# Optimization experiments

Measured on AMD Instinct MI355X. Metric: run time of the kernel, lower is better.

The kernel has to match this reference:

```python
"""One inference step of a 1-layer hybrid streaming encoder (parallel head groups).

Each layer (post-norm, DeepNorm residual scaling):
  proj = x @ w_in + b_in, with the columns split into
    conformer-conv group : GLU value a, GLU gate b            (2 x CONV_WIDTH)
    HGRN2 group          : q, forget logits f, input i, gate g (4 x HG_WIDTH)
  conv branch : u = a*sigmoid(b) -> causal depthwise conv (width 31) -> LayerNorm(channels) -> swish
  HGRN2 branch: f = lb + (1-lb)*sigmoid(f_logits), k = 1-f, q = swish(q), v = i;
                S_t = diag(f_t) S_{t-1} + k_t v_t^T, o_t = S_t^T q_t  (per head, chunkwise form)
                o -> RMSNorm(head dim) * swish(g)
  h = LayerNorm(alpha*x + concat(conv, hgrn) @ w_out)
  y = LayerNorm(alpha*h + SwiGLU(h))

Inputs:
  x_prompt   (BATCH, SEQ, D_MODEL)          first SEQ frames of new streams (positions 0..SEQ-1)
  x_sample   (DEC_BATCH, DEC_SEQ, D_MODEL)  next frames of running streams (positions PAST_LEN..)
  cache_conv (DEPTH, DEC_BATCH, CONV_KERNEL-1, CONV_WIDTH)   last 30 GLU rows before the depthwise conv
  state_hgrn (DEPTH, DEC_BATCH, HG_HEADS, HG_HEAD_DIM, HG_HEAD_DIM)  HGRN2 matrix state
  weights stacked with a leading DEPTH axis (lower bounds: DEPTH+1 slots).
Returns the tuple
  (y_prompt        (BATCH, SEQ, D_MODEL),
   y_sample        (DEC_BATCH, DEC_SEQ, D_MODEL),
   new_conv_prompt (DEPTH, BATCH, CONV_KERNEL-1, CONV_WIDTH),
   new_hgrn_prompt (DEPTH, BATCH, HG_HEADS, HG_HEAD_DIM, HG_HEAD_DIM),
   new_conv_sample (DEPTH, DEC_BATCH, CONV_KERNEL-1, CONV_WIDTH),
   new_hgrn_sample (DEPTH, DEC_BATCH, HG_HEADS, HG_HEAD_DIM, HG_HEAD_DIM))
"""
import jax, jax.numpy as jnp
from jax import lax

D_MODEL = 2048
BATCH = 4
SEQ = 2048
DEPTH = 1
DEC_BATCH = 32
DEC_SEQ = 16

CHUNK = 64
MIX_WIDTH = D_MODEL
CONV_WIDTH = MIX_WIDTH // 2
CONV_KERNEL = 31
CONV_STATE = CONV_KERNEL - 1
HG_WIDTH = MIX_WIDTH - CONV_WIDTH
HG_HEAD_DIM = 128
HG_HEADS = HG_WIDTH // HG_HEAD_DIM
HG_BLOCK = CHUNK // 4
D_FF = ((8 * D_MODEL + 767) // 768) * 256
IN_COLS = 2 * CONV_WIDTH + 4 * HG_WIDTH
SPLITS = [CONV_WIDTH, 2 * CONV_WIDTH, 2 * CONV_WIDTH + HG_WIDTH,
          2 * CONV_WIDTH + 2 * HG_WIDTH, 2 * CONV_WIDTH + 3 * HG_WIDTH]
ALPHA = (2.0 * DEPTH) ** 0.25
BETA = (8.0 * DEPTH) ** -0.25
LN_EPS = 1e-5


def layer_norm(x, g, b):
    xf = x.astype(jnp.float32)
    mu = jnp.mean(xf, -1, keepdims=True)
    var = jnp.mean(jnp.square(xf - mu), -1, keepdims=True)
    return ((xf - mu) * lax.rsqrt(var + LN_EPS) * g.astype(jnp.float32)
            + b.astype(jnp.float32)).astype(x.dtype)


def rms_norm(x, g):
    xf = x.astype(jnp.float32)
    return xf * lax.rsqrt(jnp.mean(jnp.square(xf), -1, keepdims=True) + LN_EPS) * g.astype(jnp.float32)


def conv_mixer(a, gate, hist, w_dw, b_dw, n_g, n_b):
    u = a * jax.nn.sigmoid(gate)
    u_ext = jnp.concatenate([hist.astype(u.dtype), u], axis=1)
    h = lax.conv_general_dilated(
        u_ext, w_dw[:, None, :].astype(u.dtype), window_strides=(1,), padding='VALID',
        dimension_numbers=('NWC', 'WIO', 'NWC'), feature_group_count=u.shape[-1])
    h = h + b_dw
    h = jax.nn.silu(layer_norm(h, n_g, n_b))
    return h, u_ext[:, -CONV_STATE:]


def hgrn2_block(S0, q, k, v, logf):
    L = q.shape[2]
    lc = jnp.cumsum(logf, axis=2)
    causal = jnp.tril(jnp.ones((L, L), dtype=bool))
    diff = lc[:, :, :, None, :] - lc[:, :, None, :, :]
    decay = jnp.exp(jnp.where(causal[None, None, :, :, None], diff, -jnp.inf))
    scores = jnp.einsum('bhtk,bhsk,bhtsk->bhts', q, k, decay)
    o = (jnp.einsum('bhts,bhsv->bhtv', scores, v)
         + jnp.einsum('bhtk,bhkv->bhtv', q * jnp.exp(lc), S0))
    lc_last = lc[:, :, -1:, :]
    k_to_end = k * jnp.exp(lc_last - lc)
    S1 = jnp.exp(lc_last[:, :, 0, :])[..., None] * S0 + jnp.einsum('bhsk,bhsv->bhkv', k_to_end, v)
    return S1, o


def hgrn2_scan(S0, q, k, v, logf):
    B, H, T, _ = q.shape
    n = T // HG_BLOCK

    def to_blocks(z):
        return jnp.moveaxis(z.reshape(B, H, n, HG_BLOCK, z.shape[-1]), 2, 0)

    def step(S, blk):
        return hgrn2_block(S, blk[0], blk[1], blk[2], blk[3])

    S_fin, o = lax.scan(step, S0, (to_blocks(q), to_blocks(k), to_blocks(v), to_blocks(logf)))
    o = jnp.moveaxis(o, 0, 2).reshape(B, H, T, HG_HEAD_DIM)
    return S_fin, o


def hgrn2_mixer(q_raw, f_raw, i_raw, g_raw, S0, lb, norm_g, seq_fn):
    B, T, _ = q_raw.shape

    def heads(z):
        return z.astype(jnp.float32).reshape(B, T, HG_HEADS, HG_HEAD_DIM).transpose(0, 2, 1, 3)

    f = lb + (1.0 - lb) * jax.nn.sigmoid(f_raw.astype(jnp.float32))
    f = heads(f)
    q = jax.nn.silu(heads(q_raw))
    S1, o = seq_fn(S0.astype(jnp.float32), q, 1.0 - f, heads(i_raw), jnp.log(f))
    o = rms_norm(o, norm_g)
    o = o.transpose(0, 2, 1, 3).reshape(B, T, HG_WIDTH) * jax.nn.silu(g_raw.astype(jnp.float32))
    return o.astype(q_raw.dtype), S1


def encoder_layer(x, conv_hist, hg_state, seq_fn, w_in, b_in, w_dw, b_dw, cn_g, cn_b, lb,
                  hg_norm_g, w_out, ln1_g, ln1_b, w_gate, w_up, w_down, ln2_g, ln2_b):
    proj = x @ w_in + b_in
    a, gate, q_raw, f_raw, i_raw, g_raw = jnp.split(proj, SPLITS, axis=-1)
    conv_out, conv_new = conv_mixer(a, gate, conv_hist, w_dw, b_dw, cn_g, cn_b)
    hg_out, hg_new = hgrn2_mixer(q_raw, f_raw, i_raw, g_raw, hg_state, lb, hg_norm_g, seq_fn)
    mixed = jnp.concatenate([conv_out, hg_out], axis=-1) @ w_out
    h = layer_norm(ALPHA * x + mixed, ln1_g, ln1_b)
    ffn = (jax.nn.silu(h @ w_gate) * (h @ w_up)) @ w_down
    y = layer_norm(ALPHA * h + ffn, ln2_g, ln2_b)
    return y, conv_new, hg_new


def setup_inputs(seed: int = 0) -> dict:
    key = jax.random.key(seed)
    ks = jax.random.split(key, 24)
    nrm = lambda k, s, sc: jax.random.normal(k, s, jnp.float32) * sc
    return {
        "x_prompt": nrm(ks[0], (BATCH, SEQ, D_MODEL), 1.0),
        "x_sample": nrm(ks[1], (DEC_BATCH, DEC_SEQ, D_MODEL), 1.0),
        "cache_conv": nrm(ks[2], (DEPTH, DEC_BATCH, CONV_STATE, CONV_WIDTH), 0.5),
        "state_hgrn": nrm(ks[3], (DEPTH, DEC_BATCH, HG_HEADS, HG_HEAD_DIM, HG_HEAD_DIM), 0.5),
        "w_in": nrm(ks[4], (DEPTH, D_MODEL, IN_COLS), D_MODEL ** -0.5),
        "b_in": nrm(ks[5], (DEPTH, IN_COLS), 0.02),
        "w_dw": nrm(ks[6], (DEPTH, CONV_KERNEL, CONV_WIDTH), CONV_KERNEL ** -0.5),
        "b_dw": nrm(ks[7], (DEPTH, CONV_WIDTH), 0.02),
        "conv_norm_g": 1.0 + nrm(ks[8], (DEPTH, CONV_WIDTH), 0.02),
        "conv_norm_b": nrm(ks[9], (DEPTH, CONV_WIDTH), 0.02),
        "hg_lower_bounds": nrm(ks[10], (DEPTH + 1, HG_WIDTH), 0.5),
        "hg_norm_g": 1.0 + nrm(ks[11], (DEPTH, HG_HEAD_DIM), 0.02),
        "w_out": nrm(ks[12], (DEPTH, MIX_WIDTH, D_MODEL), BETA * MIX_WIDTH ** -0.5),
        "ln1_g": 1.0 + nrm(ks[13], (DEPTH, D_MODEL), 0.02),
        "ln1_b": nrm(ks[14], (DEPTH, D_MODEL), 0.02),
        "w_gate": nrm(ks[15], (DEPTH, D_MODEL, D_FF), D_MODEL ** -0.5),
        "w_up": nrm(ks[16], (DEPTH, D_MODEL, D_FF), D_MODEL ** -0.5),
        "w_down": nrm(ks[17], (DEPTH, D_FF, D_MODEL), BETA * D_FF ** -0.5),
        "ln2_g": 1.0 + nrm(ks[18], (DEPTH, D_MODEL), 0.02),
        "ln2_b": nrm(ks[19], (DEPTH, D_MODEL), 0.02),
    }


def reference(x_prompt, x_sample, cache_conv, state_hgrn, w_in, b_in, w_dw, b_dw, conv_norm_g,
              conv_norm_b, hg_lower_bounds, hg_norm_g, w_out, ln1_g, ln1_b, w_gate, w_up, w_down,
              ln2_g, ln2_b):
    lb_all = jnp.cumsum(jax.nn.softmax(hg_lower_bounds.astype(jnp.float32), axis=0), axis=0)
    yp, ys = x_prompt, x_sample
    conv_p, hg_p, conv_s, hg_s = [], [], [], []
    for l in range(DEPTH):
        params = (w_in[l], b_in[l], w_dw[l], b_dw[l], conv_norm_g[l], conv_norm_b[l], lb_all[l],
                  hg_norm_g[l], w_out[l], ln1_g[l], ln1_b[l], w_gate[l], w_up[l], w_down[l],
                  ln2_g[l], ln2_b[l])
        hist0 = jnp.zeros((yp.shape[0], CONV_STATE, CONV_WIDTH), yp.dtype)
        S0 = jnp.zeros((yp.shape[0], HG_HEADS, HG_HEAD_DIM, HG_HEAD_DIM), jnp.float32)
        yp, cp, sp = encoder_layer(yp, hist0, S0, hgrn2_scan, *params)
        ys, cs, ss = encoder_layer(ys, cache_conv[l], state_hgrn[l], hgrn2_block, *params)
        conv_p.append(cp)
        hg_p.append(sp.astype(x_prompt.dtype))
        conv_s.append(cs.astype(cache_conv.dtype))
        hg_s.append(ss.astype(state_hgrn.dtype))
    return (yp, ys, jnp.stack(conv_p), jnp.stack(hg_p), jnp.stack(conv_s), jnp.stack(hg_s))
```

## Files before the change

### kernel.hip

```cpp
#include <hip/hip_runtime.h>
#include <hip/hip_cooperative_groups.h>
#include <cstdio>
#include <cstdint>
namespace cg = cooperative_groups;

#ifndef MK_ONE_LAUNCH
#define MK_ONE_LAUNCH 1
#endif

namespace pg8 {
#define PG8_LAS __attribute__((address_space(3)))
typedef unsigned short bf16_t;
typedef short bf16x8 __attribute__((ext_vector_type(8)));
typedef float f32x4 __attribute__((ext_vector_type(4)));
typedef unsigned u32x4 __attribute__((ext_vector_type(4)));
typedef unsigned u32x2 __attribute__((ext_vector_type(2)));
constexpr int BM = 256, BK = 64, HALF = 128, HTB = HALF * BK * 2, STAGE_BYTES = 8 * HTB, NXCD = 8, WGM = 8;

__host__ __device__ __forceinline__ int lds_byte(int r, int c) { const int st = (r >> 4) * 2 + (c >> 5), rr = r & 15, cc = c & 31, ob = rr * 64 + cc * 2; return st * 1024 + (ob ^ (((ob >> 9) & 1) << 5)); }
__host__ __device__ __forceinline__ void stage_rc(int b, int& R, int& C) { const int st = b / 1024, sb = b % 1024, swz = sb ^ (((sb >> 9) & 1) << 5); R = (st >> 1) * 16 + swz / 64; C = (st & 1) * 32 + (swz % 64) / 2; }
__host__ __device__ __forceinline__ int perm32(int rho) { const int n = rho >> 4, i = rho & 15; return 8 * (i >> 2) + 4 * n + (i & 3); }

struct Unit { int pm, pn, kt0, nkt, ks; };
struct Gemm { const bf16_t* A; const bf16_t* Bt; int M, N, K; };
// ... 224 lines not shown
            PG8_LDB(B0, 1, 0); PG8_SCHED; PG8_LDA(At, 1, 0); PG8_STAGE(PG8_SA(0, 1), a2 + hstep, voffA);
            PG8_WAIT_L(8); PG8_BAR; PG8_WAIT_L(0); PG8_MMA(0, 0, At, B0); PG8_BAR; PG8_SCHED;
            PG8_LDB(B1, 1, 1); PG8_STAGE(PG8_SB(1, 0), b3, voffB);
            PG8_BAR; PG8_WAIT_L(0); PG8_MMA(0, 1, At, B1); PG8_BAR;
            PG8_LDA(At, 1, 1); PG8_STAGE(PG8_SA(1, 0), a3, voffA);
            PG8_BAR; PG8_WAIT_L(0); PG8_MMA(1, 0, At, B0); PG8_BAR; PG8_SCHED;
            PG8_STAGE(PG8_SB(1, 1), b3 + hstep, voffB);
            PG8_WAIT_V(6); PG8_BAR; PG8_MMA(1, 1, At, B1); PG8_BAR;
            }
        }
        if constexpr (ALIGN_EPI) { if (wr == 0) PG8_BAR; }
        if constexpr (!Epi::AFTER_DRAIN) { E(acc, cur, wr, wc, fr, fq); S.done(cur); }
        if (!has_next) break;
#pragma unroll
        for (int a = 0; a < 2; ++a)
#pragma unroll
            for (int b = 0; b < 2; ++b)
#pragma unroll
                for (int m = 0; m < 4; ++m)
#pragma unroll
                    for (int n = 0; n < 2; ++n) acc[a][b][m][n] = (f32x4){0.f, 0.f, 0.f, 0.f};
        cur = nxt; cA = nA; cB = nB; ++ui;
        if constexpr (ALIGN_EPI) { if (wr == 1) PG8_BAR; }
    }
    PG8_WAIT_V(0);
    if constexpr (!ALIGN_EPI) { if (wr == 0) PG8_BAR; }
    PG8_BAR;
#undef PG8_SA
#undef PG8_SB
#undef PG8_STAGE
#undef PG8_LDA
#undef PG8_LDB
#undef PG8_MMA
#undef PG8_WAIT_V
#undef PG8_WAIT_L
#undef PG8_BAR
#undef PG8_SCHED
}
}

constexpr int D = 2048, MP = 8192, MS = 512, M = MP + MS, CW = 1024, NH = 8, HD = 128, FF = 5632, NIN = 6144;
constexpr float LN_EPS = 1e-5f;
constexpr float ALPHA = 1.189207115002721f;
constexpr int NWAVES = 8;
constexpr int LDS_BYTES = 147456;
constexpr int N_PHASES = 10;

constexpr size_t MiB = 1u << 20;
constexpr size_t WS_LB = 64 * 1024, WS_BIASP = 128 * 1024;
constexpr size_t WS_WIN = 1 * MiB, WS_WOUT = 25 * MiB, WS_WGU = 33 * MiB, WS_WDN = 77 * MiB;
constexpr size_t WS_XB = 99 * MiB, WS_MIX = 133 * MiB;
constexpr size_t WS_U = 167 * MiB, WS_Q = 184 * MiB, WS_I = 201 * MiB, WS_G = 218 * MiB, WS_F = 235 * MiB, WS_END = 269 * MiB;
constexpr size_t WS_ACT = 167 * MiB;
constexpr int SPLIT5 = 8, SPLIT8 = 11;
constexpr size_t WS_PB5 = 167 * MiB;
constexpr size_t WS_PB8 = 99 * MiB;
static_assert(WS_PB8 + (size_t)SPLIT8 * 512 * 2048 * 4 <= 167 * MiB && (32 % SPLIT5) == 0 && (88 % SPLIT8) == 0 && (32 / SPLIT5) % 2 == 0 && (88 / SPLIT8) % 2 == 0 && 32 / SPLIT5 >= 4 && 88 / SPLIT8 >= 4, "split-K layout");
static_assert(WS_ACT + (size_t)M * FF * 2 <= WS_END, "act overlay");
constexpr size_t O_Y = 0, O_NCP = (size_t)M * D, O_NHP = O_NCP + 4 * 30 * 1024, O_NCS = O_NHP + 4 * 8 * 128 * 128, O_NHS = O_NCS + 32 * 30 * 1024;
constexpr size_t O_ST = 0, O_DC = (size_t)1024 * 16384;

#define LAS __attribute__((address_space(3)))
typedef unsigned short bf16;
typedef float f32x4 __attribute__((ext_vector_type(4)));
typedef float f32x2 __attribute__((ext_vector_type(2)));
typedef unsigned v4u __attribute__((ext_vector_type(4)));
typedef unsigned v2u __attribute__((ext_vector_type(2)));
typedef float f32x16 __attribute__((ext_vector_type(16)));
typedef unsigned u32x8 __attribute__((ext_vector_type(8)));
#define CAS __attribute__((address_space(4)))
#define LDS_WAIT() asm volatile("s_waitcnt lgkmcnt(0)" ::: "memory")

__device__ __forceinline__ unsigned f2bf(float f) { unsigned u = __builtin_bit_cast(unsigned, f); return (u + 0x7fffu + ((u >> 16) & 1u)) >> 16; }
__device__ __forceinline__ unsigned pk2(float lo, float hi) { return f2bf(lo) | (f2bf(hi) << 16); }
__device__ __forceinline__ float bf2f(unsigned short b) { return __uint_as_float((unsigned)b << 16); }
__device__ __forceinline__ float sigm(float x) { return __builtin_amdgcn_rcpf(1.0f + __expf(-x)); }
__device__ __forceinline__ float wave_sum(float v) {
#pragma unroll
    for (int o = 1; o < 64; o <<= 1) v += __shfl_xor(v, o);
    return v;
}

__device__ __forceinline__ void transpose_item(const float* W, int K, int N, bf16* WT, int k0, int n0, int dst_row0, LAS float* scr, int lane) {
#pragma unroll 8
    for (int i = 0; i < 32; ++i) { const int kk = 2 * i + (lane >> 5); scr[kk * 33 + (lane & 31)] = W[(size_t)(k0 + kk) * N + n0 + (lane & 31)]; }
    LDS_WAIT(); asm volatile("" ::: "memory");
    const int c = lane & 7;
#pragma unroll
    for (int j = 0; j < 4; ++j) { const int n = (lane >> 3) + 8 * j; const LAS float* s = scr + (8 * c) * 33 + n;
        v4u o; o.x = pk2(s[0 * 33], s[1 * 33]); o.y = pk2(s[2 * 33], s[3 * 33]); o.z = pk2(s[4 * 33], s[5 * 33]); o.w = pk2(s[6 * 33], s[7 * 33]);
        *(v4u*)(WT + (size_t)(dst_row0 + n) * K + k0 + 8 * c) = o; }
    LDS_WAIT(); asm volatile("" ::: "memory");
}

__device__ __forceinline__ void ln_row(const float* src, const float* part, int npart, size_t pstride, float alpha, float* dstf, bf16* dstb, const float* g, const float* b, int lane) {
    const f32x4* xr = (const f32x4*)src + lane;
    f32x4 v[8]; float s = 0.f;
#pragma unroll
    for (int j = 0; j < 8; ++j) v[j] = xr[64 * j];
    if (npart > 0) {
#pragma unroll
        for (int j = 0; j < 8; ++j) v[j] = v[j] * alpha;
        for (int p = 0; p < npart; ++p) { const f32x4* pr = (const f32x4*)(part + (size_t)p * pstride) + lane;
#pragma unroll
            for (int j = 0; j < 8; ++j) v[j] += pr[64 * j]; }
    }
#pragma unroll
    for (int j = 0; j < 8; ++j) s += (v[j].x + v[j].y) + (v[j].z + v[j].w);
    const float mean = wave_sum(s) * (1.f / D); float s2 = 0.f;
#pragma unroll
    for (int j = 0; j < 8; ++j) { v[j] = v[j] - mean; s2 += (v[j].x * v[j].x + v[j].y * v[j].y) + (v[j].z * v[j].z + v[j].w * v[j].w); }
    const float rstd = 1.f / sqrtf(wave_sum(s2) * (1.f / D) + LN_EPS);
#pragma unroll
    for (int j = 0; j < 8; ++j) {
        const f32x4 gg = ((const f32x4*)g)[lane + 64 * j], bb = ((const f32x4*)b)[lane + 64 * j];
        const f32x4 o = v[j] * rstd * gg + bb;
        if (dstf) ((f32x4*)dstf)[lane + 64 * j] = o;
        if (dstb) { v2u w; w.x = pk2(o.x, o.y); w.y = pk2(o.z, o.w); ((v2u*)dstb)[lane + 64 * j] = w; }
    }
}

#define XB_TMO      128
#define XB_XCNT(j)  (256  + 64 * (j))
#define XB_XSUB(j)  (1280 + 64 * (j))
#define XB_XGEN(j)  (2304 + 64 * (j))
#define XB_TOP      3328
#define XB_TOPGEN   3392
#define XCD_BAR_WORDS 3456
#define XB_SPIN_CAP (1u << 18)
__device__ __forceinline__ unsigned xb_ld(unsigned* p)              { return __hip_atomic_load(p, __ATOMIC_RELAXED, __HIP_MEMORY_SCOPE_AGENT); }
__device__ __forceinline__ unsigned xb_add(unsigned* p, unsigned v) { return __hip_atomic_fetch_add(p, v, __ATOMIC_RELAXED, __HIP_MEMORY_SCOPE_AGENT); }
__device__ __forceinline__ unsigned xb_xcc_id() { return (unsigned)__builtin_amdgcn_s_getreg((3 << 11) | 20) & 0xFu; }
#define XB_SPIN(cond, bar) do { unsigned _sp = 0; while (cond) { __builtin_amdgcn_s_sleep(1); \
    if ((++_sp & 255u) == 0u) { if (xb_ld(&(bar)[XB_TMO])) break; if (_sp > XB_SPIN_CAP) { atomicAdd(&(bar)[XB_TMO], 1u); break; } } } } while (0)
struct XcdBarrier { unsigned* bar; unsigned x; volatile LAS unsigned* st; };
__device__ __forceinline__ XcdBarrier xcd_barrier_post(unsigned* bar, volatile LAS unsigned* st) {
    XcdBarrier b; b.bar = bar; b.x = xb_xcc_id(); b.st = st;
    if (threadIdx.x == 0) (void)xb_add(&bar[XB_XCNT(b.x)], 1u);
    return b;
}
__device__ __forceinline__ void xcd_barrier_complete(unsigned* bar, unsigned x, unsigned& nloc, unsigned& nx) {
    const unsigned G = gridDim.x * gridDim.y * gridDim.z;
    unsigned sum, cnt, mine, sp = 0u;
    for (;;) {
        sum = 0u; cnt = 0u; mine = 0u;
#pragma unroll
        for (unsigned j = 0; j < 16; ++j) { const unsigned c = xb_ld(&bar[XB_XCNT(j)]); sum += c; cnt += (c > 0u) ? 1u : 0u; mine = (j == x) ? c : mine; }
        if (sum == G) break;
        __builtin_amdgcn_s_sleep(1);
        if ((++sp & 255u) == 0u) { if (xb_ld(&bar[XB_TMO])) break; if (sp > XB_SPIN_CAP) { atomicAdd(&bar[XB_TMO], 1u); break; } }
    }
    nloc = mine > 0u ? mine : 1u; nx = cnt > 0u ? cnt : 1u;
}
__device__ __forceinline__ void xcd_barrier(const XcdBarrier& b) {
    asm volatile("s_waitcnt vmcnt(0)" ::: "memory");
    __syncthreads();
    if (threadIdx.x == 0) {
        unsigned* bar = b.bar;
        __builtin_amdgcn_s_waitcnt(0);
        unsigned nloc = b.st[0], nx = b.st[1];
        if (nloc == 0u) { xcd_barrier_complete(bar, b.x, nloc, nx); b.st[0] = nloc; b.st[1] = nx; }
        const unsigned old = xb_add(&bar[XB_XSUB(b.x)], 1u);
        const unsigned gen = old / nloc;
        if (old + 1u == (gen + 1u) * nloc) {
            __builtin_amdgcn_fence(__ATOMIC_RELEASE, "agent");
            asm volatile("s_waitcnt vmcnt(0)" ::: "memory");
            const unsigned og = xb_add(&bar[XB_TOP], 1u);
            const unsigned tg = og / nx;
            if (og + 1u == (tg + 1u) * nx) xb_add(&bar[XB_TOPGEN], 1u);
            else XB_SPIN(xb_ld(&bar[XB_TOPGEN]) == tg, bar);
            __builtin_amdgcn_fence(__ATOMIC_ACQUIRE, "agent");
            xb_add(&bar[XB_XGEN(b.x)], 1u);
            asm volatile("s_waitcnt vmcnt(0)" ::: "memory");
        } else {
            XB_SPIN(xb_ld(&bar[XB_XGEN(b.x)]) == gen, bar);
            __builtin_amdgcn_fence(__ATOMIC_ACQUIRE, "agent");
            asm volatile("s_waitcnt vmcnt(0)" ::: "memory");
        }
    }
    __syncthreads();
}

struct Args { const float* in[20]; float* out; unsigned char* ws; int ph_lo, ph_hi; };

__global__ void __launch_bounds__(NWAVES * 64, 2) fwd_kernel(Args args) {
    extern __shared__ __attribute__((aligned(16))) unsigned char lds_raw[];
    LAS unsigned char* lds = (LAS unsigned char*)lds_raw;
    const int tid = threadIdx.x, lane = tid & 63, wave = __builtin_amdgcn_readfirstlane(tid >> 6);
    const int G = gridDim.x, bx = blockIdx.x;
    const int gt = bx * 512 + tid, NT = G * 512;
    const int gw = bx * NWAVES + wave, NGW = G * NWAVES;

#define x_prompt (args.in[0])
#define x_sample (args.in[1])
#define cache_conv (args.in[2])
#define state_hgrn (args.in[3])
#define w_in (args.in[4])
#define b_in (args.in[5])
#define w_dw (args.in[6])
#define b_dw (args.in[7])
#define cn_g (args.in[8])
#define cn_b (args.in[9])
#define hlb (args.in[10])
#define hg_ng (args.in[11])
#define w_out (args.in[12])
#define ln1_g (args.in[13])
#define ln1_b (args.in[14])
#define w_gate (args.in[15])
#define w_up (args.in[16])
#define w_down (args.in[17])
#define ln2_g (args.in[18])
#define ln2_b (args.in[19])
#define out (args.out)
#define ws (args.ws)
#define LB ((float*)(ws + WS_LB))
#define BIASP ((float*)(ws + WS_BIASP))
#define WIN ((bf16*)(ws + WS_WIN))
#define WOUT ((bf16*)(ws + WS_WOUT))
#define WGU ((bf16*)(ws + WS_WGU))
#define WDN ((bf16*)(ws + WS_WDN))
#define XB ((bf16*)(ws + WS_XB))
#define MIX ((bf16*)(ws + WS_MIX))
#define U ((bf16*)(ws + WS_U))
#define Q ((bf16*)(ws + WS_Q))
#define F ((float*)(ws + WS_F))
#define I ((bf16*)(ws + WS_I))
#define Gt ((bf16*)(ws + WS_G))
#define ACT ((bf16*)(ws + WS_ACT))
#define ST (out + O_ST)
#define DC (out + O_DC)

    const int lo = args.ph_lo, hi = args.ph_hi;
    volatile LAS unsigned* MISC = (volatile LAS unsigned*)(lds + LDS_BYTES - 64);
    if (tid < 16) MISC[tid] = 0u;
    __syncthreads();
    XcdBarrier xbar = xcd_barrier_post((unsigned*)ws, MISC + 8);
#ifndef PH_MASK
#define PH_MASK 0x3ff
#endif
#define IN(k) (((PH_MASK >> (k)) & 1) && lo <= (k) && (k) < hi)
#ifndef REP_MASK
#define REP_MASK 0
#endif
#define NREP(k) (1 + ((REP_MASK >> (k)) & 1))
#define SEAM(k) do { if (IN(k) && IN((k) + 1)) { xcd_barrier(xbar); } } while (0)
    if (hi > 1000) cg::this_grid().sync();

    if (IN(0)) for (int rep_ = 0; rep_ < NREP(0); ++rep_) { if (rep_) xcd_barrier(xbar);
        LAS float* scr = (LAS float*)(lds + wave * 16384);
        constexpr int I_IN = 32 * 192, I_OUT = 32 * 64, I_G = 32 * 176, I_DN = 88 * 64;
        constexpr int NITEMS = I_IN + I_OUT + 2 * I_G + I_DN;
        for (int it = gw; it < NITEMS; it += NGW) {
            int r = it; const float* W; int K, N; bf16* WT; int kind;
            if (r < I_IN) { kind = 0; W = w_in; K = D; N = NIN; WT = WIN; }
            else if ((r -= I_IN) < I_OUT) { kind = 1; W = w_out; K = D; N = D; WT = WOUT; }
            else if ((r -= I_OUT) < I_G) { kind = 2; W = w_gate; K = D; N = FF; WT = WGU; }
            else if ((r -= I_G) < I_G) { kind = 3; W = w_up; K = D; N = FF; WT = WGU; }
            else { r -= I_G; kind = 4; W = w_down; K = FF; N = D; WT = WDN; }
            const int nblk = N / 32, kb = r / nblk, nb = r % nblk, k0 = 64 * kb, n0 = 32 * nb;
            int dst;
            if (kind == 0) dst = n0 < 2048 ? ((n0 & 1023) >> 7) * 256 + (n0 >> 10) * 128 + (n0 & 127) : n0;
            else if (kind == 2) dst = (n0 >> 7) * 256 + (n0 & 127);
            else if (kind == 3) dst = (n0 >> 7) * 256 + 128 + (n0 & 127);
            else dst = n0;
            transpose_item(W, K, N, WT, k0, n0, dst, scr, lane);
        }
        constexpr int NV = M * D / 8, NVP = MP * D / 8;
        for (int i = gt; i < NV; i += NT) {
            const float* src = i < NVP ? x_prompt + (size_t)i * 8 : x_sample + (size_t)(i - NVP) * 8;
            const f32x4 a = *(const f32x4*)src, b = *(const f32x4*)(src + 4);
            v4u o; o.x = pk2(a.x, a.y); o.y = pk2(a.z, a.w); o.z = pk2(b.x, b.y); o.w = pk2(b.z, b.w);
            *(v4u*)(XB + (size_t)i * 8) = o;
        }
        for (int i = gt; i < 1024; i += NT) LB[i] = sigm(hlb[i] - hlb[1024 + i]);
        for (int i = gt; i < NIN; i += NT) { const int orig = i < 2048 ? ((i & 255) >> 7) * 1024 + (i >> 8) * 128 + (i & 127) : i; BIASP[i] = b_in[orig]; }
    }
    SEAM(0);
#ifdef EXTRA_SYNCS
    for (int i_ = 0; i_ < EXTRA_SYNCS; ++i_) cg::this_grid().sync();
#endif

    if (IN(1)) for (int rep_ = 0; rep_ < NREP(1); ++rep_) { if (rep_) xcd_barrier(xbar);
        pg8::Gemm g{XB, WIN, M, NIN, D}; pg8::StaticOrder S; S.init(M, NIN, D, G, bx);
        pg8::EpiProj E{U, Q, F, BIASP, LB};
        pg8::gemm_phase<pg8::EpiProj, pg8::StaticOrder, true, true>(lds, g, S, E);
    }
    SEAM(1);

    if (IN(2)) for (int rep_ = 0; rep_ < NREP(2); ++rep_) { if (rep_) xcd_barrier(xbar);
        LAS float* redc = (LAS float*)(lds + 60000 / 16 * 16); LAS float* tot = redc + 128;
        for (int it = bx; it < 1024 + 1088; it += G) {
            __syncthreads();
            if (it < 1024) {
                const int bh = it >> 5, c = it & 31, b = bh >> 3, h = bh & 7;
                const int row0 = b * 2048 + c * 64;
                LAS bf16* KEt = (LAS bf16*)lds;
                LAS bf16* Vt = (LAS bf16*)(lds + 18432);
                LAS float* Tq = (LAS float*)(lds + 36864);
                const int k = tid & 127, qtr = __builtin_amdgcn_readfirstlane(tid >> 7);
                float lf[16], kk[16]; unsigned short iv[16];
#pragma unroll
                for (int s_ = 0; s_ < 16; ++s_) { const size_t gi = (size_t)(row0 + qtr * 16 + s_) * 1024 + h * 128 + k; const float f = F[gi]; lf[s_] = __log2f(f); kk[s_] = 1.0f - f; iv[s_] = I[gi]; }
                float run = 0.f; float suf[16];
#pragma unroll
                for (int s_ = 15; s_ >= 0; --s_) { suf[s_] = run; run += lf[s_]; }
                Tq[qtr * 128 + k] = run;
                { v4u w0, w1;
                  w0.x = iv[0] | ((unsigned)iv[1] << 16); w0.y = iv[2] | ((unsigned)iv[3] << 16); w0.z = iv[4] | ((unsigned)iv[5] << 16); w0.w = iv[6] | ((unsigned)iv[7] << 16);
                  w1.x = iv[8] | ((unsigned)iv[9] << 16); w1.y = iv[10] | ((unsigned)iv[11] << 16); w1.z = iv[12] | ((unsigned)iv[13] << 16); w1.w = iv[14] | ((unsigned)iv[15] << 16);
                  *(LAS v4u*)(Vt + k * 72 + qtr * 16) = w0; *(LAS v4u*)(Vt + k * 72 + qtr * 16 + 8) = w1; }
                __syncthreads();
                float later = 0.f, total = 0.f;
#pragma unroll
                for (int q2 = 0; q2 < 4; ++q2) { const float tq = Tq[q2 * 128 + k]; total += tq; later += q2 > qtr ? tq : 0.f; }
                { float ke[16];
#pragma unroll
                  for (int s_ = 0; s_ < 16; ++s_) ke[s_] = kk[s_] * exp2f(suf[s_] + later);
                  v4u w0, w1;
                  w0.x = pk2(ke[0], ke[1]); w0.y = pk2(ke[2], ke[3]); w0.z = pk2(ke[4], ke[5]); w0.w = pk2(ke[6], ke[7]);
                  w1.x = pk2(ke[8], ke[9]); w1.y = pk2(ke[10], ke[11]); w1.z = pk2(ke[12], ke[13]); w1.w = pk2(ke[14], ke[15]);
                  *(LAS v4u*)(KEt + k * 72 + qtr * 16) = w0; *(LAS v4u*)(KEt + k * 72 + qtr * 16 + 8) = w1; }
                if (qtr == 0) DC[it * 128 + k] = exp2f(total);
                __syncthreads();
                { const int r = lane & 15, q = lane >> 4;
                  const pg8::bf16x8 a0 = *(const LAS pg8::bf16x8*)(Vt + (16 * wave + r) * 72 + 8 * q), a1 = *(const LAS pg8::bf16x8*)(Vt + (16 * wave + r) * 72 + 8 * q + 32);
                  float* sp = ST + (size_t)it * 16384 + (size_t)(16 * wave + 4 * q) * 128 + r;
#pragma unroll
                  for (int kt = 0; kt < 8; ++kt) {
                      const pg8::bf16x8 b0 = *(const LAS pg8::bf16x8*)(KEt + (16 * kt + r) * 72 + 8 * q), b1 = *(const LAS pg8::bf16x8*)(KEt + (16 * kt + r) * 72 + 8 * q + 32);
                      f32x4 acc = (f32x4){0.f, 0.f, 0.f, 0.f};
                      acc = __builtin_amdgcn_mfma_f32_16x16x32_bf16(a0, b0, acc, 0, 0, 0);
                      acc = __builtin_amdgcn_mfma_f32_16x16x32_bf16(a1, b1, acc, 0, 0, 0);
#pragma unroll
                      for (int j = 0; j < 4; ++j) sp[j * 128 + 16 * kt] = acc[j];
                  } }
            } else {
                const int m0 = (it - 1024) * 8;
                const bool samp = m0 >= MP;
                int t0, seq0; const float* hist = cache_conv;
                if (!samp) { t0 = m0 & 2047; seq0 = m0 - t0; }
                else { const int sbi = (m0 - MP) >> 4; t0 = (m0 - MP) & 15; seq0 = MP + sbi * 16; hist = cache_conv + (size_t)sbi * 30 * 1024; }
                LAS float* hbuf = (LAS float*)(lds + 16384);
                float s1[8], s2[8];
#pragma unroll
                for (int t = 0; t < 8; ++t) { s1[t] = 0.f; s2[t] = 0.f; }
#pragma unroll 1
                for (int p = 0; p < 2; ++p) {
                    const int c = tid + p * 512;
                    const unsigned cb2 = (unsigned)c * 2u, cb4 = (unsigned)c * 4u;
                    float w0[38];
#pragma unroll
                    for (int jj = 0; jj < 38; ++jj) {
                        const int tr = t0 - 30 + jj;
                        float a = 0.f;
                        if (tr >= 0) a = bf2f(*(const bf16*)((const char*)(U + (size_t)(seq0 + tr) * 1024) + cb2));
                        else if (samp) a = *(const float*)((const char*)(hist + (30 + tr) * 1024) + cb4);
                        w0[jj] = a;
                    }
                    float a0[8];
                    { const float bb = *(const float*)((const char*)b_dw + cb4);
#pragma unroll
                      for (int t = 0; t < 8; ++t) a0[t] = bb; }
#pragma unroll
                    for (int j = 0; j < 31; ++j) { const float wv = *(const float*)((const char*)(w_dw + j * 1024) + cb4);
#pragma unroll
                        for (int t = 0; t < 8; ++t) a0[t] += wv * w0[t + j]; }
#pragma unroll
                    for (int t = 0; t < 8; ++t) { hbuf[t * 1024 + c] = a0[t]; s1[t] += a0[t]; s2[t] += a0[t] * a0[t]; }
                }
                float st[16];
#pragma unroll
                for (int t = 0; t < 8; ++t) { st[t] = wave_sum(s1[t]); st[8 + t] = wave_sum(s2[t]); }
                if (lane == 0) {
#pragma unroll
                    for (int i = 0; i < 16; ++i) redc[wave * 16 + i] = st[i];
                }
                __syncthreads();
                if (tid < 16) { float s = 0.f;
#pragma unroll
                    for (int w = 0; w < 8; ++w) s += redc[w * 16 + tid];
                    tot[tid] = s; }
                __syncthreads();
                const int c = 2 * tid;
                const f32x2 gg = *(const f32x2*)(cn_g + c), bb2 = *(const f32x2*)(cn_b + c);
#pragma unroll
                for (int t = 0; t < 8; ++t) {
                    const float mu = tot[t] * (1.f / 1024.f); float var = tot[8 + t] * (1.f / 1024.f) - mu * mu; var = var > 0.f ? var : 0.f;
                    const float rstd = 1.f / sqrtf(var + LN_EPS);
                    const f32x2 hv = *(const LAS f32x2*)(hbuf + t * 1024 + c);
                    float y0 = (hv.x - mu) * rstd * gg.x + bb2.x, y1 = (hv.y - mu) * rstd * gg.y + bb2.y;
                    y0 = y0 * sigm(y0); y1 = y1 * sigm(y1);
                    *(unsigned*)(MIX + (size_t)(m0 + t) * 2048 + c) = pk2(y0, y1);
                }
            }
        }
        for (int i = gt; i < 4 * 30 * 1024; i += NT) { const int b = i / 30720, j = (i >> 10) % 30, c = i & 1023;
            out[O_NCP + i] = bf2f(U[(size_t)(b * 2048 + 2018 + j) * 1024 + c]); }
        for (int i = gt; i < 32 * 30 * 1024; i += NT) { const int sb = i / 30720, j = (i >> 10) % 30, c = i & 1023;
            out[O_NCS + i] = j < 14 ? cache_conv[(size_t)sb * 30720 + (16 + j) * 1024 + c] : bf2f(U[(size_t)(MP + sb * 16 + j - 14) * 1024 + c]); }
    }
    SEAM(2);

    if (IN(3)) {
        for (int e = gt; e < 32 * 4096; e += NT) {
            const int bh = e >> 12, r = e & 4095, v = r >> 5, k4 = r & 31;
            f32x4 S = (f32x4){0.f, 0.f, 0.f, 0.f};
#pragma unroll 8
            for (int c = 0; c < 32; ++c) {
                f32x4* p = (f32x4*)(ST + ((size_t)(bh * 32 + c) * 128 + v) * 128 + k4 * 4);
                const f32x4 A = *p; const f32x4 d = *(const f32x4*)(DC + (bh * 32 + c) * 128 + k4 * 4);
                *p = S; S = S * d + A;
            }
            float* o = out + O_NHP + (size_t)bh * 16384 + (size_t)(k4 * 4) * 128 + v;
            o[0] = S.x; o[128] = S.y; o[256] = S.z; o[384] = S.w;
        }
    }
    SEAM(3);

    if (IN(4)) for (int rep_ = 0; rep_ < NREP(4); ++rep_) { if (rep_) xcd_barrier(xbar);
        LAS float* vl = (LAS float*)lds; LAS float* red = (LAS float*)(lds + 8192);
        for (int it = bx; it < 1024 + 256; it += G) {
          if (it < 1024) {
            const int bh = it >> 5, c = it & 31, h = bh & 7, row0 = (bh >> 3) * 2048 + c * 64;
            LAS bf16* St = (LAS bf16*)lds;
            LAS bf16* QD = (LAS bf16*)(lds + 34816);
            LAS bf16* Vt = (LAS bf16*)(lds + 52224);
            LAS bf16* Pm = (LAS bf16*)(lds + 70656);
            LAS bf16* QDI = (LAS bf16*)(lds + 79872);
            LAS bf16* KD = (LAS bf16*)(lds + 97280);
            LAS float* Tq = (LAS float*)(lds + 140800);
            LAS float* Ob = (LAS float*)(lds + 79872);
            __syncthreads();
            const int k = tid & 127, qtr = __builtin_amdgcn_readfirstlane(tid >> 7);
            float pre[16], kk[16], qq[16]; unsigned short iv[16];
#pragma unroll
            for (int s_ = 0; s_ < 16; ++s_) { const size_t gi = (size_t)(row0 + qtr * 16 + s_) * 1024 + h * 128 + k; const float f = F[gi]; pre[s_] = __log2f(f); kk[s_] = 1.0f - f; qq[s_] = bf2f(Q[gi]); iv[s_] = I[gi]; }
            { const float* sp = ST + (size_t)it * 16384;
#pragma unroll
              for (int j = 0; j < 8; ++j) { const int e = tid + 512 * j, v = e >> 5, k4 = e & 31; const f32x4 x = *(const f32x4*)(sp + (size_t)e * 4);
                  v2u w; w.x = pk2(x.x, x.y); w.y = pk2(x.z, x.w); *(LAS v2u*)(St + v * 136 + k4 * 4) = w; } }
#pragma unroll
            for (int s_ = 1; s_ < 16; ++s_) pre[s_] += pre[s_ - 1];
            const float tot = pre[15];
            Tq[qtr * 128 + k] = tot;
            { v4u w0, w1;
              w0.x = iv[0] | ((unsigned)iv[1] << 16); w0.y = iv[2] | ((unsigned)iv[3] << 16); w0.z = iv[4] | ((unsigned)iv[5] << 16); w0.w = iv[6] | ((unsigned)iv[7] << 16);
              w1.x = iv[8] | ((unsigned)iv[9] << 16); w1.y = iv[10] | ((unsigned)iv[11] << 16); w1.z = iv[12] | ((unsigned)iv[13] << 16); w1.w = iv[14] | ((unsigned)iv[15] << 16);
              *(LAS v4u*)(Vt + k * 72 + qtr * 16) = w0; *(LAS v4u*)(Vt + k * 72 + qtr * 16 + 8) = w1; }
            const int kdoff = qtr == 0 ? 0 : (qtr == 1 ? 16 : (qtr == 2 ? 48 : 96));
#pragma unroll
            for (int s_ = 0; s_ < 16; ++s_) {
                QDI[(16 * qtr + s_) * 136 + k] = (bf16)f2bf(qq[s_] * exp2f(pre[s_]));
                KD[(kdoff + 16 * qtr + s_) * 136 + k] = (bf16)f2bf(kk[s_] * exp2f(-pre[s_]));
            }
            __syncthreads();
            { float lb_ = 0.f;
#pragma unroll
              for (int q2 = 0; q2 < 4; ++q2) lb_ += q2 < qtr ? Tq[q2 * 128 + k] : 0.f;
#pragma unroll
              for (int s_ = 0; s_ < 16; ++s_) QD[(16 * qtr + s_) * 136 + k] = (bf16)f2bf(qq[s_] * exp2f(pre[s_] + lb_));
              float gap = 0.f;
              for (int i = qtr + 1; i < 4; ++i) {
                  const int off = i == 1 ? 16 : (i == 2 ? 48 : 96);
#pragma unroll
                  for (int s_ = 0; s_ < 16; ++s_) KD[(off + 16 * qtr + s_) * 136 + k] = (bf16)f2bf(kk[s_] * exp2f((tot - pre[s_]) + gap));
                  gap += Tq[i * 128 + k];
              } }
            __syncthreads();
            const int r = lane & 15, q = lane >> 4;
            for (int n = wave; n < 10; n += 8) {
                const int i = n == 0 ? 0 : (n < 3 ? 1 : (n < 6 ? 2 : 3)), j = n - (i == 0 ? 0 : (i == 1 ? 1 : (i == 2 ? 3 : 6)));
                const int off = i == 0 ? 0 : (i == 1 ? 16 : (i == 2 ? 48 : 96));
                f32x4 acc = (f32x4){0.f, 0.f, 0.f, 0.f};
// ... 202 lines not shown
```

Baseline: 1.227 ms.

## Defer weight transposes into GEMM tail and restructure depthwise conv tiles

Phase 0 now transposes only w_in. The w_out, gate/up and down weights are transposed by the blocks left idle in the last wave of the input-projection GEMM, so this work fills tail idle time instead of delaying the GEMM. The transpose now uses vectorized float4 global loads, and the x conversion loop is unrolled. The depthwise conv path now handles 16 rows per block with two channels per thread, buffer loads and an interior fast path, and computes LayerNorm statistics per row from LDS instead of cross-wave partial sums. This halves the number of conv items and cuts redundant window loads, at the cost of more registers per thread.

```diff
diff --git a/kernel.hip b/kernel.hip
--- a/kernel.hip
+++ b/kernel.hip
@@ -330,8 +330,12 @@
 }
 
 __device__ __forceinline__ void transpose_item(const float* W, int K, int N, bf16* WT, int k0, int n0, int dst_row0, LAS float* scr, int lane) {
-#pragma unroll 8
-    for (int i = 0; i < 32; ++i) { const int kk = 2 * i + (lane >> 5); scr[kk * 33 + (lane & 31)] = W[(size_t)(k0 + kk) * N + n0 + (lane & 31)]; }
+    { f32x4 v[8];
+      const int kq = lane >> 3, n4 = (lane & 7) * 4;
+#pragma unroll
+      for (int i = 0; i < 8; ++i) v[i] = *(const f32x4*)(W + (size_t)(k0 + 8 * i + kq) * N + n0 + n4);
+#pragma unroll
+      for (int i = 0; i < 8; ++i) { LAS float* d = scr + (8 * i + kq) * 33 + n4; d[0] = v[i].x; d[1] = v[i].y; d[2] = v[i].z; d[3] = v[i].w; } }
     LDS_WAIT(); asm volatile("" ::: "memory");
     const int c = lane & 7;
 #pragma unroll
@@ -496,24 +500,14 @@
 
     if (IN(0)) for (int rep_ = 0; rep_ < NREP(0); ++rep_) { if (rep_) xcd_barrier(xbar);
         LAS float* scr = (LAS float*)(lds + wave * 16384);
-        constexpr int I_IN = 32 * 192, I_OUT = 32 * 64, I_G = 32 * 176, I_DN = 88 * 64;
-        constexpr int NITEMS = I_IN + I_OUT + 2 * I_G + I_DN;
-        for (int it = gw; it < NITEMS; it += NGW) {
-            int r = it; const float* W; int K, N; bf16* WT; int kind;
-            if (r < I_IN) { kind = 0; W = w_in; K = D; N = NIN; WT = WIN; }
-            else if ((r -= I_IN) < I_OUT) { kind = 1; W = w_out; K = D; N = D; WT = WOUT; }
-            else if ((r -= I_OUT) < I_G) { kind = 2; W = w_gate; K = D; N = FF; WT = WGU; }
-            else if ((r -= I_G) < I_G) { kind = 3; W = w_up; K = D; N = FF; WT = WGU; }
-            else { r -= I_G; kind = 4; W = w_down; K = FF; N = D; WT = WDN; }
-            const int nblk = N / 32, kb = r / nblk, nb = r % nblk, k0 = 64 * kb, n0 = 32 * nb;
-            int dst;
-            if (kind == 0) dst = n0 < 2048 ? ((n0 & 1023) >> 7) * 256 + (n0 >> 10) * 128 + (n0 & 127) : n0;
-            else if (kind == 2) dst = (n0 >> 7) * 256 + (n0 & 127);
-            else if (kind == 3) dst = (n0 >> 7) * 256 + 128 + (n0 & 127);
-            else dst = n0;
-            transpose_item(W, K, N, WT, k0, n0, dst, scr, lane);
+        constexpr int I_IN = 32 * 192;
+        for (int it = gw; it < I_IN; it += NGW) {
+            const int nblk = NIN / 32, kb = it / nblk, nb = it % nblk, k0 = 64 * kb, n0 = 32 * nb;
+            const int dst = n0 < 2048 ? ((n0 & 1023) >> 7) * 256 + (n0 >> 10) * 128 + (n0 & 127) : n0;
+            transpose_item(w_in, D, NIN, WIN, k0, n0, dst, scr, lane);
         }
         constexpr int NV = M * D / 8, NVP = MP * D / 8;
+#pragma unroll 4
         for (int i = gt; i < NV; i += NT) {
             const float* src = i < NVP ? x_prompt + (size_t)i * 8 : x_sample + (size_t)(i - NVP) * 8;
             const f32x4 a = *(const f32x4*)src, b = *(const f32x4*)(src + 4);
@@ -532,12 +526,33 @@
         pg8::Gemm g{XB, WIN, M, NIN, D}; pg8::StaticOrder S; S.init(M, NIN, D, G, bx);
         pg8::EpiProj E{U, Q, F, BIASP, LB};
         pg8::gemm_phase<pg8::EpiProj, pg8::StaticOrder, true, true>(lds, g, S, E);
+        const int nlast = S.nitems % G;
+        if (nlast > 0 && bx >= nlast) {
+            LAS float* scr = (LAS float*)(lds + wave * 16384);
+            constexpr int I_OUT = 32 * 64, I_G = 32 * 176, I_DN = 88 * 64;
+            const int gw2 = (bx - nlast) * NWAVES + wave, NGW2 = (G - nlast) * NWAVES;
+            for (int it = gw2; it < I_OUT + 2 * I_G + I_DN; it += NGW2) {
+                int r = it; const float* W; int K, N; bf16* WT; int kind;
+                if (r < I_OUT) { kind = 1; W = w_out; K = D; N = D; WT = WOUT; }
+                else if ((r -= I_OUT) < I_G) { kind = 2; W = w_gate; K = D; N = FF; WT = WGU; }
+                else if ((r -= I_G) < I_G) { kind = 3; W = w_up; K = D; N = FF; WT = WGU; }
+                else { r -= I_G; kind = 4; W = w_down; K = FF; N = D; WT = WDN; }
+                const int nblk = N / 32, kb = r / nblk, nb = r % nblk, k0 = 64 * kb, n0 = 32 * nb;
+                int dst;
+                if (kind == 2) dst = (n0 >> 7) * 256 + (n0 & 127);
+                else if (kind == 3) dst = (n0 >> 7) * 256 + 128 + (n0 & 127);
+                else dst = n0;
+                transpose_item(W, K, N, WT, k0, n0, dst, scr, lane);
+            }
+        }
     }
     SEAM(1);
 
     if (IN(2)) for (int rep_ = 0; rep_ < NREP(2); ++rep_) { if (rep_) xcd_barrier(xbar);
-        LAS float* redc = (LAS float*)(lds + 60000 / 16 * 16); LAS float* tot = redc + 128;
-        for (int it = bx; it < 1024 + 1088; it += G) {
+        for (int it = bx; it < 1024 + 544; it += G) {
+#ifdef P2_PROBE
+            if (rep_ == 1 && ((P2_PROBE == 1) == (it >= 1024))) continue;
+#endif
             __syncthreads();
             if (it < 1024) {
                 const int bh = it >> 5, c = it & 31, b = bh >> 3, h = bh & 7;
@@ -583,60 +598,63 @@
                       for (int j = 0; j < 4; ++j) sp[j * 128 + 16 * kt] = acc[j];
                   } }
             } else {
-                const int m0 = (it - 1024) * 8;
+                const int m0 = (it - 1024) * 16;
                 const bool samp = m0 >= MP;
                 int t0, seq0; const float* hist = cache_conv;
                 if (!samp) { t0 = m0 & 2047; seq0 = m0 - t0; }
-                else { const int sbi = (m0 - MP) >> 4; t0 = (m0 - MP) & 15; seq0 = MP + sbi * 16; hist = cache_conv + (size_t)sbi * 30 * 1024; }
+                else { t0 = 0; seq0 = m0; hist = cache_conv + (size_t)((m0 - MP) >> 4) * 30 * 1024; }
+                const int hrow0 = samp ? ((m0 - MP) >> 4) * 30 : 0;
+                const __amdgpu_buffer_rsrc_t rU = __builtin_amdgcn_make_buffer_rsrc((void*)U, 0, M * 1024 * 2, 0x00020000);
+                const __amdgpu_buffer_rsrc_t rH = __builtin_amdgcn_make_buffer_rsrc((void*)cache_conv, 0, 32 * 30 * 1024 * 4, 0x00020000);
+                const __amdgpu_buffer_rsrc_t rW = __builtin_amdgcn_make_buffer_rsrc((void*)w_dw, 0, 31 * 1024 * 4, 0x00020000);
+                const bool interior = t0 >= 30;
                 LAS float* hbuf = (LAS float*)(lds + 16384);
-                float s1[8], s2[8];
-#pragma unroll
-                for (int t = 0; t < 8; ++t) { s1[t] = 0.f; s2[t] = 0.f; }
-#pragma unroll 1
-                for (int p = 0; p < 2; ++p) {
-                    const int c = tid + p * 512;
-                    const unsigned cb2 = (unsigned)c * 2u, cb4 = (unsigned)c * 4u;
-                    float w0[38];
-#pragma unroll
-                    for (int jj = 0; jj < 38; ++jj) {
-                        const int tr = t0 - 30 + jj;
-                        float a = 0.f;
-                        if (tr >= 0) a = bf2f(*(const bf16*)((const char*)(U + (size_t)(seq0 + tr) * 1024) + cb2));
-                        else if (samp) a = *(const float*)((const char*)(hist + (30 + tr) * 1024) + cb4);
-                        w0[jj] = a;
+                LAS f32x2* stat = (LAS f32x2*)(lds + 16384 + 65536);
+                const int c = 2 * tid;
+                f32x2 acc[16];
+                { const f32x2 bb = *(const f32x2*)(b_dw + c);
+#pragma unroll
+                  for (int t = 0; t < 16; ++t) acc[t] = bb; }
+#pragma unroll
+                for (int ch = 0; ch < 2; ++ch) {
+                    const int j0 = ch * 16, nj = ch ? 15 : 16;
+                    f32x2 win[31];
+                    if (interior) {
+                        const int rb = (seq0 + t0 - 30 + j0) * 2048;
+#pragma unroll
+                        for (int xi = 0; xi < 31; ++xi) if (xi < nj + 15) { const unsigned pw = __builtin_amdgcn_raw_buffer_load_b32(rU, 4 * tid, rb + xi * 2048, 0); win[xi] = (f32x2){__uint_as_float(pw << 16), __uint_as_float(pw & 0xffff0000u)}; }
+                    } else {
+#pragma unroll
+                        for (int xi = 0; xi < 31; ++xi) if (xi < nj + 15) {
+                            const int tr = t0 - 30 + j0 + xi;
+                            f32x2 wv = (f32x2){0.f, 0.f};
+                            if (tr >= 0) { const unsigned pw = __builtin_amdgcn_raw_buffer_load_b32(rU, 4 * tid, (seq0 + tr) * 2048, 0); wv = (f32x2){__uint_as_float(pw << 16), __uint_as_float(pw & 0xffff0000u)}; }
+                            else if (samp) { const v2u hv = __builtin_amdgcn_raw_buffer_load_b64(rH, 8 * tid, (hrow0 + 30 + tr) * 4096, 0); wv = (f32x2){__uint_as_float(hv.x), __uint_as_float(hv.y)}; }
+                            win[xi] = wv;
+                        }
                     }
-                    float a0[8];
-                    { const float bb = *(const float*)((const char*)b_dw + cb4);
-#pragma unroll
-                      for (int t = 0; t < 8; ++t) a0[t] = bb; }
-#pragma unroll
-                    for (int j = 0; j < 31; ++j) { const float wv = *(const float*)((const char*)(w_dw + j * 1024) + cb4);
-#pragma unroll
-                        for (int t = 0; t < 8; ++t) a0[t] += wv * w0[t + j]; }
-#pragma unroll
-                    for (int t = 0; t < 8; ++t) { hbuf[t * 1024 + c] = a0[t]; s1[t] += a0[t]; s2[t] += a0[t] * a0[t]; }
+#pragma unroll
+                    for (int jj = 0; jj < 16; ++jj) if (jj < nj) { const v2u wu = __builtin_amdgcn_raw_buffer_load_b64(rW, 8 * tid, (j0 + jj) * 4096, 0); const f32x2 w2 = (f32x2){__uint_as_float(wu.x), __uint_as_float(wu.y)};
+#pragma unroll
+                        for (int t = 0; t < 16; ++t) acc[t] += w2 * win[t + jj]; }
+                    asm volatile("" ::: "memory");
                 }
-                float st[16];
-#pragma unroll
-                for (int t = 0; t < 8; ++t) { st[t] = wave_sum(s1[t]); st[8 + t] = wave_sum(s2[t]); }
-                if (lane == 0) {
-#pragma unroll
-                    for (int i = 0; i < 16; ++i) redc[wave * 16 + i] = st[i];
-                }
+#pragma unroll
+                for (int t = 0; t < 16; ++t) *(LAS f32x2*)(hbuf + t * 1024 + c) = acc[t];
                 __syncthreads();
-                if (tid < 16) { float s = 0.f;
-#pragma unroll
-                    for (int w = 0; w < 8; ++w) s += redc[w * 16 + tid];
-                    tot[tid] = s; }
+#pragma unroll
+                for (int tt = 0; tt < 2; ++tt) { const int t = 2 * wave + tt; float s1 = 0.f, s2 = 0.f;
+#pragma unroll
+                    for (int i = 0; i < 4; ++i) { const f32x4 x = *(const LAS f32x4*)(hbuf + t * 1024 + 4 * lane + 256 * i); s1 += (x.x + x.y) + (x.z + x.w); s2 += (x.x * x.x + x.y * x.y) + (x.z * x.z + x.w * x.w); }
+                    s1 = wave_sum(s1); s2 = wave_sum(s2);
+                    const float mu = s1 * (1.f / 1024.f); float var = s2 * (1.f / 1024.f) - mu * mu; var = var > 0.f ? var : 0.f;
+                    if (lane == 0) stat[t] = (f32x2){mu, 1.f / sqrtf(var + LN_EPS)}; }
                 __syncthreads();
-                const int c = 2 * tid;
                 const f32x2 gg = *(const f32x2*)(cn_g + c), bb2 = *(const f32x2*)(cn_b + c);
 #pragma unroll
-                for (int t = 0; t < 8; ++t) {
-                    const float mu = tot[t] * (1.f / 1024.f); float var = tot[8 + t] * (1.f / 1024.f) - mu * mu; var = var > 0.f ? var : 0.f;
-                    const float rstd = 1.f / sqrtf(var + LN_EPS);
-                    const f32x2 hv = *(const LAS f32x2*)(hbuf + t * 1024 + c);
-                    float y0 = (hv.x - mu) * rstd * gg.x + bb2.x, y1 = (hv.y - mu) * rstd * gg.y + bb2.y;
+                for (int t = 0; t < 16; ++t) {
+                    const f32x2 st2 = stat[t];
+                    float y0 = (acc[t].x - st2.x) * st2.y * gg.x + bb2.x, y1 = (acc[t].y - st2.x) * st2.y * gg.y + bb2.y;
                     y0 = y0 * sigm(y0); y1 = y1 * sigm(y1);
                     *(unsigned*)(MIX + (size_t)(m0 + t) * 2048 + c) = pk2(y0, y1);
                 }
```

New measurement: 1.141 ms. 7.0% less time.
